# Kernel tuning notes

Measured on AMD Instinct MI355X. Metric: run time of the kernel, lower is better.

Reference implementation:

```python
"""Hybrid decoder trunk: DEPTH layers, each with four parallel causal token mixers plus a squared-ReLU MLP.

Each layer: h = RMSNorm(x); one combined projection of h gives q/k/v for four mixers
(stick-breaking attention, dilated sliding-window attention, forgetting attention,
differential attention), FoX forget logits and per-branch gate logits. Every branch output
(256 wide) is projected to D_MODEL, the branches are merged by per-channel sigmoid gates, and
one output projection is added to the residual. Then x += W_down relu(W_up RMSNorm(x))^2.
A final RMSNorm is applied. Input x: (BATCH, SEQ, D_MODEL) float32. Output: same shape.
"""
import math
import jax, jax.numpy as jnp
from jax import lax
import numpy as np

D_MODEL = 1024
BATCH = 8
SEQ = 2048
DEPTH = 2

HEAD_DIM = 64
BLOCK_Q = 128
N_SB_HEADS = 4
DIL_PATTERNS = ((128, 1), (512, 4), (2048, 16))
N_DIL_GROUPS = len(DIL_PATTERNS)
N_DIL_HEADS = 4
N_FOX_HEADS = 4
N_DIFF_HEADS = 4
DIFF_QK_DIM = HEAD_DIM // 2
N_BRANCH = 4
BRANCH_WIDTH = 4 * HEAD_DIM
D_FF = 4 * D_MODEL
RMS_EPS = 1e-6
N_ALIBI = N_DIL_GROUPS * N_DIL_HEADS + N_DIFF_HEADS

SB_W = N_SB_HEADS * HEAD_DIM
DIL_W = N_DIL_GROUPS * N_DIL_HEADS * HEAD_DIM
FOX_W = N_FOX_HEADS * HEAD_DIM
DIFF_QK_W = N_DIFF_HEADS * 2 * DIFF_QK_DIM
DIFF_V_W = N_DIFF_HEADS * HEAD_DIM
GATE_W = N_BRANCH * D_MODEL
SPLIT_SIZES = (SB_W,) * 3 + (DIL_W,) * 3 + (FOX_W,) * 3 + (N_FOX_HEADS,) + (DIFF_QK_W, DIFF_QK_W, DIFF_V_W) + (GATE_W,)
D_IN = sum(SPLIT_SIZES)
SPLIT_OFFSETS = tuple(sum(SPLIT_SIZES[:i + 1]) for i in range(len(SPLIT_SIZES) - 1))


def rms_norm(x, g):
    xf = x.astype(jnp.float32)
    y = xf * lax.rsqrt(jnp.mean(xf * xf, axis=-1, keepdims=True) + RMS_EPS)
    return (y * g.astype(jnp.float32)).astype(x.dtype)


def alibi_slopes():
    return jnp.asarray(2.0 ** (-8.0 * np.arange(1, N_ALIBI + 1) / N_ALIBI), dtype=jnp.float32)


def _stick_breaking(q_blk, k, v, dist):
    z = jnp.einsum('bqhd,bshd->bhqs', q_blk, k).astype(jnp.float32) * (HEAD_DIM ** -0.5)
    strict = dist > 0
    log_keep = jnp.where(strict, jax.nn.log_sigmoid(-z), 0.0)
    log_between = lax.cumsum(log_keep, axis=3, reverse=True) - log_keep
    a = jnp.where(strict, jnp.exp(jax.nn.log_sigmoid(z) + log_between), 0.0)
    return jnp.einsum('bhqs,bshd->bqhd', a.astype(v.dtype), v)


def _dilated(q_blk, k, v, t_idx, slopes):
    outs, lses = [], []
    for g, (window, dil) in enumerate(DIL_PATTERNS):
        dists = dil * jnp.arange(window // dil + 1)
        idx = t_idx[:, None] - dists[None, :]
        valid = idx >= 0
        idx = jnp.maximum(idx, 0)
        kg = jnp.take(k[:, :, g], idx, axis=1)
        vg = jnp.take(v[:, :, g], idx, axis=1)
        s = jnp.einsum('bqhd,bqnhd->bhqn', q_blk[:, :, g], kg).astype(jnp.float32) * (HEAD_DIM ** -0.5)
        s = s - slopes[g][:, None, None] * dists.astype(jnp.float32)
        s = jnp.where(valid, s, -jnp.inf)
        lse = jax.nn.logsumexp(s, axis=-1)
        p = jnp.exp(s - lse[..., None])
        outs.append(jnp.einsum('bhqn,bqnhd->bqhd', p.astype(v.dtype), vg))
        lses.append(lse)
    alpha = jax.nn.softmax(jnp.stack(lses, axis=0), axis=0)
    alpha = jnp.transpose(alpha, (0, 1, 3, 2))[..., None]
    return jnp.sum(alpha.astype(v.dtype) * jnp.stack(outs, axis=0), axis=0)


def _forgetting(q_blk, k, v, cum_blk, cum, dist):
    s = jnp.einsum('bqhd,bshd->bhqs', q_blk, k).astype(jnp.float32) * (HEAD_DIM ** -0.5)
    s = s + jnp.transpose(cum_blk, (0, 2, 1))[..., None] - jnp.transpose(cum, (0, 2, 1))[:, :, None, :]
    p = jax.nn.softmax(jnp.where(dist >= 0, s, -jnp.inf), axis=-1)
    return jnp.einsum('bhqs,bshd->bqhd', p.astype(v.dtype), v)


def _differential(q_blk, k, v, dist, slopes, lam):
    s = jnp.einsum('bqhcd,bshcd->bchqs', q_blk, k).astype(jnp.float32) * (DIFF_QK_DIM ** -0.5)
    s = s - slopes[:, None, None] * dist.astype(jnp.float32)
    p = jax.nn.softmax(jnp.where(dist >= 0, s, -jnp.inf), axis=-1)
    w = p[:, 0] - lam * p[:, 1]
    return jnp.einsum('bhqs,bshd->bqhd', w.astype(v.dtype), v)


def _token_mixers(h, w_in, b_forget, lam, diff_g, diff_out_scale, slopes_dil, slopes_diff):
    bsz, seq, _ = h.shape
    proj = h @ w_in
    (qa, ka, va, qb, kb, vb, qc, kc, vc, f_logit, qd, kd, vd, gate_logit) = jnp.split(proj, SPLIT_OFFSETS, axis=-1)
    qa, ka, va = (a.reshape(bsz, seq, N_SB_HEADS, HEAD_DIM) for a in (qa, ka, va))
    qb, kb, vb = (a.reshape(bsz, seq, N_DIL_GROUPS, N_DIL_HEADS, HEAD_DIM) for a in (qb, kb, vb))
    qc, kc, vc = (a.reshape(bsz, seq, N_FOX_HEADS, HEAD_DIM) for a in (qc, kc, vc))
    qd, kd = (a.reshape(bsz, seq, N_DIFF_HEADS, 2, DIFF_QK_DIM) for a in (qd, kd))
    vd = vd.reshape(bsz, seq, N_DIFF_HEADS, HEAD_DIM)
    log_f = jax.nn.log_sigmoid(f_logit.astype(jnp.float32) + b_forget.astype(jnp.float32))
    cum = jnp.cumsum(log_f, axis=1)
    s_idx = jnp.arange(seq)

    def block(q0):
        t_idx = q0 + jnp.arange(BLOCK_Q)
        dist = t_idx[:, None] - s_idx[None, :]
        sl = lambda a: lax.dynamic_slice_in_dim(a, q0, BLOCK_Q, axis=1)
        return (_stick_breaking(sl(qa), ka, va, dist),
                _dilated(sl(qb), kb, vb, t_idx, slopes_dil),
                _forgetting(sl(qc), kc, vc, sl(cum), cum, dist),
                _differential(sl(qd), kd, vd, dist, slopes_diff, lam))

    o_a, o_b, o_c, o_d = lax.map(block, jnp.arange(seq // BLOCK_Q) * BLOCK_Q)
    unblock = lambda o: jnp.moveaxis(o, 0, 1).reshape(bsz, seq, o.shape[3], o.shape[4])
    o_d = rms_norm(unblock(o_d), diff_g) * diff_out_scale
    ys = jnp.stack([unblock(o_a), unblock(o_b), unblock(o_c), o_d], axis=2)
    return ys.reshape(bsz, seq, N_BRANCH, BRANCH_WIDTH), gate_logit


def setup_inputs(seed: int = 0) -> dict:
    key = jax.random.key(seed)
    ks = jax.random.split(key, 16)
    nrm = lambda k, shape, scale: jax.random.normal(k, shape, jnp.float32) * scale
    return {
        'x': nrm(ks[0], (BATCH, SEQ, D_MODEL), 1.0),
        'mix_norm_g': 1.0 + nrm(ks[1], (DEPTH, D_MODEL), 0.05),
        'w_in': nrm(ks[2], (DEPTH, D_MODEL, D_IN), D_MODEL ** -0.5),
        'b_forget': jax.random.uniform(ks[3], (DEPTH, N_FOX_HEADS), jnp.float32, 1.0, 4.0),
        'lambda_q1': nrm(ks[4], (DEPTH, DIFF_QK_DIM), 0.1),
        'lambda_k1': nrm(ks[5], (DEPTH, DIFF_QK_DIM), 0.1),
        'lambda_q2': nrm(ks[6], (DEPTH, DIFF_QK_DIM), 0.1),
        'lambda_k2': nrm(ks[7], (DEPTH, DIFF_QK_DIM), 0.1),
        'diff_norm_g': 1.0 + nrm(ks[8], (DEPTH, HEAD_DIM), 0.05),
        'w_branch': nrm(ks[9], (DEPTH, N_BRANCH, BRANCH_WIDTH, D_MODEL), BRANCH_WIDTH ** -0.5),
        'w_out': nrm(ks[10], (DEPTH, D_MODEL, D_MODEL), D_MODEL ** -0.5),
        'mlp_norm_g': 1.0 + nrm(ks[11], (DEPTH, D_MODEL), 0.05),
        'w_up': nrm(ks[12], (DEPTH, D_MODEL, D_FF), D_MODEL ** -0.5),
        'w_down': nrm(ks[13], (DEPTH, D_FF, D_MODEL), D_FF ** -0.5),
        'final_norm_g': 1.0 + nrm(ks[14], (D_MODEL,), 0.05),
    }


def reference(x, mix_norm_g, w_in, b_forget, lambda_q1, lambda_k1, lambda_q2, lambda_k2, diff_norm_g, w_branch, w_out, mlp_norm_g, w_up, w_down, final_norm_g):
    bsz, seq, _ = x.shape
    slopes = alibi_slopes()
    n0, n1 = N_DIL_HEADS, N_DIL_HEADS + N_DIFF_HEADS
    slopes_dil = jnp.stack([slopes[:n0], slopes[n1:n1 + N_DIL_HEADS], slopes[n1 + N_DIL_HEADS:]], axis=0)
    slopes_diff = slopes[n0:n1]
    for l in range(DEPTH):
        lambda_init = 0.8 - 0.6 * math.exp(-0.3 * l)
        lam = (jnp.exp(jnp.sum(lambda_q1[l].astype(jnp.float32) * lambda_k1[l].astype(jnp.float32)))
               - jnp.exp(jnp.sum(lambda_q2[l].astype(jnp.float32) * lambda_k2[l].astype(jnp.float32))) + lambda_init)
        h = rms_norm(x, mix_norm_g[l])
        ys, gate_logit = _token_mixers(h, w_in[l], b_forget[l], lam, diff_norm_g[l], 1.0 - lambda_init, slopes_dil, slopes_diff)
        branch = jnp.einsum('bsnc,ncd->bsnd', ys, w_branch[l])
        gates = jax.nn.sigmoid(gate_logit.reshape(bsz, seq, N_BRANCH, D_MODEL))
        x = x + jnp.sum(gates * branch, axis=2) @ w_out[l]
        h = rms_norm(x, mlp_norm_g[l])
        x = x + jnp.square(jax.nn.relu(h @ w_up[l])) @ w_down[l]
    return rms_norm(x, final_norm_g)
```

## Files before the change

### kernel.hip

```cpp
#include <hip/hip_runtime.h>
#include <hip/hip_cooperative_groups.h>
#include <cstdio>
#include <cstdint>
namespace cg = cooperative_groups;

#define LAS __attribute__((address_space(3)))
typedef unsigned short bf16_t;
typedef short bf16x8 __attribute__((ext_vector_type(8)));
typedef float f32x4 __attribute__((ext_vector_type(4)));
typedef float f32x16 __attribute__((ext_vector_type(16)));
typedef unsigned u32x4 __attribute__((ext_vector_type(4)));
typedef unsigned u32x2 __attribute__((ext_vector_type(2)));
typedef float f32x2_t __attribute__((ext_vector_type(2)));
typedef __bf16 bf16x2_t __attribute__((ext_vector_type(2)));

constexpr int DM = 1024, BATCH = 8, SEQ = 2048, DEPTH = 2, TOK = BATCH * SEQ, DFF = 4096, DIN = 8708;
constexpr int HT = TOK / 2;
constexpr int NPROJ = 35 * 256;
constexpr int LDQK = 6 * 256;
constexpr int HSEQ = SEQ * 64;
constexpr float LOG2E = 1.4426950408889634f, LN2 = 0.6931471805599453f;
constexpr float RMS_EPS = 1e-6f;

constexpr size_t MiB = 1u << 20;
// ... 9 lines not shown
constexpr size_t WS_YS = 90 * MiB;
constexpr size_t WS_DILO = 106 * MiB;
constexpr size_t WS_LSE = 118 * MiB;
constexpr size_t WS_LSE2 = 118 * MiB + 512 * 1024;
constexpr size_t WS_FL = 119 * MiB + 512 * 1024;
constexpr size_t WS_QK = 120 * MiB;
constexpr size_t WS_KF = 144 * MiB;
constexpr size_t WS_VT = 168 * MiB;
constexpr size_t WS_GATE = 192 * MiB;
constexpr size_t WS_HMLP = 120 * MiB;
constexpr size_t WS_END = 256 * MiB;

constexpr int LDS_BYTES = 147456;
constexpr int NWAVES = 8;
#ifndef WGM_P1
#define WGM_P1 4
#endif
#ifndef WGM_P5
#define WGM_P5 8
#endif

__device__ __forceinline__ unsigned cvtpk(float lo, float hi) { f32x2_t v = {lo, hi}; bf16x2_t b = __builtin_convertvector(v, bf16x2_t); return __builtin_bit_cast(unsigned, b); }
__device__ __forceinline__ float bflo(unsigned w) { return __uint_as_float(w << 16); }
__device__ __forceinline__ float bfhi(unsigned w) { return __uint_as_float(w & 0xffff0000u); }
__device__ __forceinline__ float ex2(float x) { return __builtin_amdgcn_exp2f(x); }
__device__ __forceinline__ float lg2(float x) { return __builtin_amdgcn_logf(x); }
__device__ __forceinline__ float x32_sum(float v) { auto r = __builtin_amdgcn_permlane32_swap(__float_as_uint(v), __float_as_uint(v), false, false); return __uint_as_float(r[0]) + __uint_as_float(r[1]); }
__device__ __forceinline__ float x32_max(float v) { auto r = __builtin_amdgcn_permlane32_swap(__float_as_uint(v), __float_as_uint(v), false, false); return fmaxf(__uint_as_float(r[0]), __uint_as_float(r[1])); }
__device__ __forceinline__ float x32_partner(float v, int hi) { auto r = __builtin_amdgcn_permlane32_swap(__float_as_uint(v), __float_as_uint(v), false, false); return hi ? __uint_as_float(r[0]) : __uint_as_float(r[1]); }
template <int X> __device__ __forceinline__ float swz_xor(float v) { return __uint_as_float((unsigned)__builtin_amdgcn_ds_swizzle((int)__float_as_uint(v), (X << 10) | 0x1f)); }
__device__ __forceinline__ float x16_sum(float v) { return v + swz_xor<16>(v); }
__device__ __forceinline__ float wave_sum(float v) { v += swz_xor<1>(v); v += swz_xor<2>(v); v += swz_xor<4>(v); v += swz_xor<8>(v); v += swz_xor<16>(v); return x32_sum(v); }

namespace pg8 {
constexpr int BM = 256, BK = 64, HALF = 128, HTB = HALF * BK * 2, STAGE_BYTES = 8 * HTB, NXCD = 8, WGM = 8;
__host__ __device__ __forceinline__ int lds_byte(int r, int c) { const int st = (r >> 4) * 2 + (c >> 5), rr = r & 15, cc = c & 31, ob = rr * 64 + cc * 2; return st * 1024 + (ob ^ (((ob >> 9) & 1) << 5)); }
__host__ __device__ __forceinline__ void stage_rc(int b, int& R, int& C) { const int st = b / 1024, sb = b % 1024, swz = sb ^ (((sb >> 9) & 1) << 5); R = (st >> 1) * 16 + swz / 64; C = (st & 1) * 32 + (swz % 64) / 2; }
__host__ __device__ __forceinline__ int perm32(int rho) { const int n = rho >> 4, i = rho & 15; return 8 * (i >> 2) + 4 * n + (i & 3); }

struct Unit { int pm, pn, aux; };
struct Gemm { const bf16_t* A; const bf16_t* Bt; int lda, ldb, K; long a_aux, b_aux; };

struct StaticOrder {
    int nM, nN, nwg, G, c, wgm;
    __device__ void init(int M, int N, int G_, int c_, int wgm_ = WGM) { nM = M / BM; nN = N / BM; nwg = nM * nN; G = G_; c = c_; wgm = wgm_; }
    __device__ bool next(int i, Unit& u) const {
        const long L = (long)i * G + c; if (L >= nwg) return false;
        int wgid = (int)L; { const int q = nwg / NXCD, r = nwg % NXCD, xcd = wgid % NXCD, off = wgid / NXCD; wgid = (xcd < r ? xcd * (q + 1) : r * (q + 1) + (xcd - r) * q) + off; }
        const int nig = wgm * nN, gid = wgid / nig, fm = gid * wgm, gsz = (nM - fm) < wgm ? (nM - fm) : wgm;
        u.pm = fm + ((wgid % nig) % gsz); u.pn = (wgid % nig) / gsz; u.aux = 0; return true;
    }
};
struct BranchOrder {
    int c, G;
    __device__ bool next(int i, Unit& u) const { const int t = c + (i >> 1) * G; if (t >= 256) return false; const int x = t & 7, j = t >> 3; u.pm = x + 8 * (j >> 3); u.pn = j & 7; u.aux = i & 1; return true; }
};

template <class Epi, class Sched, bool ALIGN_EPI, bool HALFB = false>
__device__ __forceinline__ void gemm_phase(LAS unsigned char* lds, const Gemm g, const Sched& S, const Epi& E) {
    int tid_ = threadIdx.x; asm volatile("" : "+v"(tid_));
    const int tid = tid_, wid = __builtin_amdgcn_readfirstlane(tid >> 6), lane = tid & 63, wr = wid >> 2, wc = wid & 3, fr = lane & 15, fq = lane >> 4;
    int nt_ = g.K / BK; asm volatile("" : "+s"(nt_)); const int nt = nt_;
    unsigned voffA[2], voffB[2];
#pragma unroll
    for (int i = 0; i < 2; ++i) { int R, C; stage_rc(tid * 16 + i * 8192, R, C); const int Rb = Epi::PERM ? ((R & ~31) + perm32(R & 31)) : R;
        voffA[i] = (unsigned)(R * g.lda + C) * 2u; voffB[i] = (unsigned)(Rb * g.ldb + C) * 2u; }
    const size_t kstep = (size_t)(BK * 2);
    const size_t hstepA = (size_t)HALF * g.lda * 2, hstepB = (size_t)HALF * g.ldb * 2;
    const size_t tstepA = 2 * hstepA, tstepB = 2 * hstepB;
    const unsigned ldsw = (unsigned)wid * 1024u;
    const int aoff = lds_byte(wr * 64 + fr, fq * 8), boff = lds_byte(wc * 32 + fr, fq * 8);
#define PG8_SA(b, h) (((b) * 2 + (h)) * HTB)
#define PG8_SB(b, h) ((4 + (b) * 2 + (h)) * HTB)
#define PG8_STAGE(bufoff, gbase, voff) do { _Pragma("unroll") for (int _i = 0; _i < 2; ++_i) \
        __builtin_amdgcn_global_load_lds((const unsigned*)((const char*)(gbase) + (voff)[_i]), (LAS unsigned*)(lds + (bufoff) + ldsw + _i * 8192), 16, 0, 0); } while (0)
#define PG8_LDA(dst, b, h) do { _Pragma("unroll") for (int m = 0; m < 4; ++m) _Pragma("unroll") for (int k = 0; k < 2; ++k) dst[m][k] = *(const LAS bf16x8*)(lds + PG8_SA(b, h) + aoff + m * 2048 + k * 1024); } while (0)
#define PG8_LDB(dst, b, h) do { _Pragma("unroll") for (int n = 0; n < 2; ++n) _Pragma("unroll") for (int k = 0; k < 2; ++k) dst[n][k] = *(const LAS bf16x8*)(lds + PG8_SB(b, h) + boff + n * 2048 + k * 1024); } while (0)
#define PG8_MMA(ai, bj, At, Bt) do { __builtin_amdgcn_s_setprio(1); _Pragma("unroll") for (int m = 0; m < 4; ++m) _Pragma("unroll") for (int n = 0; n < 2; ++n) _Pragma("unroll") for (int k = 0; k < 2; ++k) \
        acc[ai][bj][m][n] = __builtin_amdgcn_mfma_f32_16x16x32_bf16(Bt[n][k], At[m][k], acc[ai][bj][m][n], 0, 0, 0); __builtin_amdgcn_s_setprio(0); } while (0)
#define PG8_MMA2(ai) do { if constexpr (HALFB) { if (lo) { PG8_MMA(ai, 0, At, B0); } else { PG8_MMA(ai, 1, At, B1); } } else { PG8_MMA(ai, 0, At, B0); PG8_MMA(ai, 1, At, B1); } } while (0)
#define PG8_WAIT_V(n) asm volatile("s_waitcnt vmcnt(" #n ")" ::: "memory")
#define PG8_WAIT_L(n) asm volatile("s_waitcnt lgkmcnt(" #n ")" ::: "memory")
#define PG8_BAR __builtin_amdgcn_s_barrier()
#define PG8_SCHED __builtin_amdgcn_sched_barrier(0)
#define PG8_UA(u) ((const char*)g.A + (size_t)(u).pm * tstepA + (size_t)(u).aux * (size_t)g.a_aux)
#define PG8_UB(u) ((const char*)g.Bt + (size_t)(u).pn * tstepB + (size_t)(u).aux * (size_t)g.b_aux)
    Unit cur, nxt; int ui = 0;
    if (!S.next(0, cur)) return;
    f32x4 acc[2][2][4][2];
#pragma unroll
    for (int a = 0; a < 2; ++a)
#pragma unroll
        for (int b = 0; b < 2; ++b)
// ... 57 lines not shown
#undef PG8_SCHED
#undef PG8_UA
#undef PG8_UB
}

__device__ __forceinline__ float row_rstd(const float* ssq, int row, int fq) {
    const f32x4 a = *(const f32x4*)(ssq + (size_t)row * 16 + 4 * fq);
    float s = (a[0] + a[1]) + (a[2] + a[3]);
    s = x16_sum(s); s = x32_sum(s);
    return __builtin_amdgcn_rsqf(s * (1.0f / DM) + RMS_EPS);
}
__device__ __forceinline__ int pos16(int o) { return 8 * ((o >> 2) & 1) + 4 * (o >> 3) + (o & 3); }

struct EpiProj {
    static constexpr bool PERM = true;
    const float* ssq; int row_base; bf16_t* QK; bf16_t* KF; bf16_t* VT; float* FL; bf16_t* GATE;
    __device__ __forceinline__ void operator()(const f32x4 (&acc)[2][2][4][2], const Unit& u, int wr, int wc, int fr, int fq) const {
        const int pn = u.pn;
        const int lrow0 = u.pm * BM + wr * 64 + fr;
        float rs[2][4];
#pragma unroll
        for (int ai = 0; ai < 2; ++ai)
#pragma unroll
            for (int m = 0; m < 4; ++m) rs[ai][m] = row_rstd(ssq, row_base + lrow0 + ai * HALF + m * 16, fq);
        const int cin = wc * 32 + 8 * fq;
        if (pn >= 19) {
#pragma unroll
            for (int ai = 0; ai < 2; ++ai)
#pragma unroll
                for (int m = 0; m < 4; ++m) { const int lrow = lrow0 + ai * HALF + m * 16; const float s = rs[ai][m];
#pragma unroll
                    for (int bj = 0; bj < 2; ++bj) { const f32x4 v0 = acc[ai][bj][m][0] * s, v1 = acc[ai][bj][m][1] * s;
                        u32x4 w; w.x = cvtpk(v0[0], v0[1]); w.y = cvtpk(v0[2], v0[3]); w.z = cvtpk(v1[0], v1[1]); w.w = cvtpk(v1[2], v1[3]);
                        *(u32x4*)(GATE + (size_t)lrow * 4096 + (pn - 19) * 256 + bj * HALF + cin) = w; } }
        } else if (pn == 18) {
            if (wc == 0 && fq == 0) {
#pragma unroll
                for (int ai = 0; ai < 2; ++ai)
#pragma unroll
                    for (int m = 0; m < 4; ++m) { const int lrow = lrow0 + ai * HALF + m * 16; *(f32x4*)(FL + (size_t)lrow * 4) = acc[ai][0][m][0] * rs[ai][m]; }
            }
        } else if (pn == 2 || (pn >= 9 && pn <= 11) || pn == 14 || pn == 17) {
            int vhb, rsh;
            if (pn == 2) { vhb = 0; rsh = 0; } else if (pn == 14) { vhb = 16; rsh = 0; } else if (pn == 17) { vhb = 20; rsh = 0; } else { const int gI = pn - 9; vhb = 4 + 4 * gI; rsh = 2 * gI; }
            const int slsh = 11 - rsh, rmask = (1 << rsh) - 1;
#pragma unroll
            for (int ai = 0; ai < 2; ++ai)
#pragma unroll
                for (int m = 0; m < 4; ++m) { const int lrow = lrow0 + ai * HALF + m * 16; const float s = rs[ai][m];
                    const int bl = lrow >> 11, t = lrow & (SEQ - 1); int p = ((t & rmask) << slsh) + (t >> rsh); p = (p & ~15) | pos16(p & 15);
                    const int kb = p >> 5, q = p & 31;
                    bf16_t* base = VT + (size_t)(bl * 24 + vhb) * HSEQ + (size_t)kb * 2048 + (q >> 4) * 512 + ((q >> 3) & 1) * 256 + (q & 7);
#pragma unroll
                    for (int bj = 0; bj < 2; ++bj) { const int c0 = bj * HALF + cin;
                        bf16_t* bp = base + (size_t)(c0 >> 6) * HSEQ + ((c0 >> 5) & 1) * 1024 + (c0 & 31) * 8;
                        const f32x4 v0 = acc[ai][bj][m][0] * s, v1 = acc[ai][bj][m][1] * s;
                        const unsigned w0 = cvtpk(v0[0], v0[1]), w1 = cvtpk(v0[2], v0[3]), w2 = cvtpk(v1[0], v1[1]), w3 = cvtpk(v1[2], v1[3]);
                        bp[0 * 8] = (bf16_t)(w0 & 0xffff); bp[1 * 8] = (bf16_t)(w0 >> 16); bp[2 * 8] = (bf16_t)(w1 & 0xffff); bp[3 * 8] = (bf16_t)(w1 >> 16);
                        bp[4 * 8] = (bf16_t)(w2 & 0xffff); bp[5 * 8] = (bf16_t)(w2 >> 16); bp[6 * 8] = (bf16_t)(w3 & 0xffff); bp[7 * 8] = (bf16_t)(w3 >> 16); } }
        } else {
            const bool isK = (pn == 1) || (pn >= 6 && pn <= 8) || pn == 13 || pn == 16;
            int slot = 0, khb = 0, rsh = 0;
            if (pn <= 1) { slot = 0; khb = 0; } else if (pn <= 8) { const int gI = (pn - 3) % 3; rsh = 2 * gI; slot = 1 + gI; khb = 4 + 4 * gI; } else if (pn <= 13) { slot = 4; khb = 16; } else { slot = 5; khb = 20; }
            const int slsh = 11 - rsh, rmask = (1 << rsh) - 1;
#pragma unroll
            for (int ai = 0; ai < 2; ++ai)
#pragma unroll
                for (int m = 0; m < 4; ++m) { const int lrow = lrow0 + ai * HALF + m * 16; const float s = rs[ai][m];
                    const int bl = lrow >> 11, t = lrow & (SEQ - 1); const int p = ((t & rmask) << slsh) + (t >> rsh);
#pragma unroll
                    for (int bj = 0; bj < 2; ++bj) { const f32x4 v0 = acc[ai][bj][m][0] * s, v1 = acc[ai][bj][m][1] * s;
                        u32x4 w; w.x = cvtpk(v0[0], v0[1]); w.y = cvtpk(v0[2], v0[3]); w.z = cvtpk(v1[0], v1[1]); w.w = cvtpk(v1[2], v1[3]);
                        const int c0 = bj * HALF + cin;
                        if (isK) { const int dcol = c0 & 63;
                            *(u32x4*)(KF + (size_t)(bl * 24 + khb + (c0 >> 6)) * HSEQ + (size_t)(p >> 5) * 2048 + (dcol >> 4) * 512 + (((dcol >> 3) & 1) * 32 + (p & 31)) * 8) = w; }
                        else *(u32x4*)(QK + (size_t)(bl * SEQ + p) * LDQK + slot * 256 + c0) = w; } }
        }
    }
};

struct EpiBranch {
    static constexpr bool PERM = true;
    const bf16_t* GATE; bf16_t* MERGED; int row_base;
    __device__ __forceinline__ static float sg(float g) { return __builtin_amdgcn_rcpf(1.0f + ex2(-g * LOG2E)); }
    __device__ __forceinline__ static u32x4 mix(const u32x4 ga, const u32x4 gb, const u32x4 ow, const f32x4 a0, const f32x4 a1, const f32x4 b0, const f32x4 b1) {
        const float o0 = sg(bflo(ga.x)) * a0[0] + sg(bflo(gb.x)) * b0[0] + bflo(ow.x), o1 = sg(bfhi(ga.x)) * a0[1] + sg(bfhi(gb.x)) * b0[1] + bfhi(ow.x);
        const float o2 = sg(bflo(ga.y)) * a0[2] + sg(bflo(gb.y)) * b0[2] + bflo(ow.y), o3 = sg(bfhi(ga.y)) * a0[3] + sg(bfhi(gb.y)) * b0[3] + bfhi(ow.y);
        const float o4 = sg(bflo(ga.z)) * a1[0] + sg(bflo(gb.z)) * b1[0] + bflo(ow.z), o5 = sg(bfhi(ga.z)) * a1[1] + sg(bfhi(gb.z)) * b1[1] + bfhi(ow.z);
        const float o6 = sg(bflo(ga.w)) * a1[2] + sg(bflo(gb.w)) * b1[2] + bflo(ow.w), o7 = sg(bfhi(ga.w)) * a1[3] + sg(bfhi(gb.w)) * b1[3] + bfhi(ow.w);
        u32x4 w; w.x = cvtpk(o0, o1); w.y = cvtpk(o2, o3); w.z = cvtpk(o4, o5); w.w = cvtpk(o6, o7); return w;
    }
    __device__ __forceinline__ void operator()(const f32x4 (&acc)[2][2][4][2], const Unit& u, int wr, int wc, int fr, int fq) const {
        const int p = u.aux; const int lrow0 = u.pm * BM + wr * 64 + fr; const int d0 = u.pn * 128 + wc * 32 + 8 * fq;
        const bf16_t* gbase = GATE + (size_t)lrow0 * 4096 + (2 * p) * 1024 + d0; bf16_t* mbase = MERGED + (size_t)(row_base + lrow0) * DM + d0;
        const u32x4 zero = {0u, 0u, 0u, 0u};
#pragma unroll
        for (int ai = 0; ai < 2; ++ai)
#pragma unroll
            for (int mp = 0; mp < 2; ++mp) {
                u32x4 ga[2], gb[2], ow[2];
#pragma unroll
                for (int mm = 0; mm < 2; ++mm) { const size_t ro = (size_t)(ai * HALF + (2 * mp + mm) * 16);
                    ga[mm] = *(const u32x4*)(gbase + ro * 4096); gb[mm] = *(const u32x4*)(gbase + ro * 4096 + 1024);
                    ow[mm] = zero; if (p > 0) ow[mm] = *(const u32x4*)(mbase + ro * DM); }
#pragma unroll
                for (int mm = 0; mm < 2; ++mm) { const int m = 2 * mp + mm; const size_t ro = (size_t)(ai * HALF + m * 16);
                    *(u32x4*)(mbase + ro * DM) = mix(ga[mm], gb[mm], ow[mm], acc[ai][0][m][0], acc[ai][0][m][1], acc[ai][1][m][0], acc[ai][1][m][1]); }
                asm volatile("" ::: "memory");
            }
    }
};

struct EpiResid {
    static constexpr bool PERM = true;
    const float* Xin; float* X; bf16_t* XB; float* ssq;
    __device__ __forceinline__ void operator()(const f32x4 (&acc)[2][2][4][2], const Unit& u, int wr, int wc, int fr, int fq) const {
        const int row0 = u.pm * BM + wr * 64 + fr; const int col0 = u.pn * BM + wc * 32 + 8 * fq;
#pragma unroll
        for (int ai = 0; ai < 2; ++ai)
#pragma unroll
            for (int m = 0; m < 4; ++m) { const int row = row0 + ai * HALF + m * 16; float sq = 0.f;
#pragma unroll
                for (int bj = 0; bj < 2; ++bj) { const int col = col0 + bj * HALF; f32x4* xp = (f32x4*)(X + (size_t)row * DM + col); const f32x4* xi = (const f32x4*)(Xin + (size_t)row * DM + col);
                    const f32x4 x0 = xi[0] + acc[ai][bj][m][0], x1 = xi[1] + acc[ai][bj][m][1];
                    xp[0] = x0; xp[1] = x1;
                    u32x4 w; w.x = cvtpk(x0[0], x0[1]); w.y = cvtpk(x0[2], x0[3]); w.z = cvtpk(x1[0], x1[1]); w.w = cvtpk(x1[2], x1[3]);
                    *(u32x4*)(XB + (size_t)row * DM + col) = w;
                    sq += (x0[0] * x0[0] + x0[1] * x0[1]) + (x0[2] * x0[2] + x0[3] * x0[3]) + (x1[0] * x1[0] + x1[1] * x1[1]) + (x1[2] * x1[2] + x1[3] * x1[3]); }
                sq = x16_sum(sq); sq = x32_sum(sq);
                if (fq == 0) ssq[(size_t)row * 16 + u.pn * 4 + wc] = sq; if (m & 1) asm volatile("" ::: "memory"); }
    }
};

struct EpiFinal {
    static constexpr bool PERM = true;
    const float* X; float* out; float* ssq; const float* gfin; unsigned* cnt;
    __device__ __forceinline__ void operator()(f32x4 (&acc)[2][2][4][2], const Unit& u, int wr, int wc, int fr, int fq) const {
        const int row0 = u.pm * BM + wr * 64 + fr; const int col0 = u.pn * BM + wc * 32 + 8 * fq;
#pragma unroll
        for (int ai = 0; ai < 2; ++ai)
#pragma unroll
            for (int m = 0; m < 4; ++m) { const int row = row0 + ai * HALF + m * 16; float sq = 0.f;
// ... 272 lines not shown
        R += total;
        const bf16x8 pf0 = pack8(s, 0), pf1 = pack8(s, 8);
        o0 = MFMA32(cv.v[0], pf0, o0); o0 = MFMA32(cv.v[1], pf1, o0); o1 = MFMA32(cv.v[2], pf0, o1); o1 = MFMA32(cv.v[3], pf1, o1);
        if (__all(R < -150.0f)) break;
    }
}

#define XB_TMO      128
#define XB_XCNT(j)  (256  + 64 * (j))
#define XB_XSUB(j)  (1280 + 64 * (j))
#define XB_XGEN(j)  (2304 + 64 * (j))
#define XB_TOP      3328
#define XB_TOPGEN   3392
#define XCD_BAR_WORDS 3456
#define XB_SPIN_CAP (1u << 18)
__device__ __forceinline__ unsigned xb_ld(unsigned* p)              { return __hip_atomic_load(p, __ATOMIC_RELAXED, __HIP_MEMORY_SCOPE_AGENT); }
__device__ __forceinline__ unsigned xb_add(unsigned* p, unsigned v) { return __hip_atomic_fetch_add(p, v, __ATOMIC_RELAXED, __HIP_MEMORY_SCOPE_AGENT); }
__device__ __forceinline__ unsigned xb_xcc_id() { return (unsigned)__builtin_amdgcn_s_getreg((3 << 11) | 20) & 0xFu; }
#define XB_SPIN(cond, bar) do { unsigned _sp = 0; while (cond) { __builtin_amdgcn_s_sleep(1); \
    if ((++_sp & 255u) == 0u) { if (xb_ld(&(bar)[XB_TMO])) break; if (_sp > XB_SPIN_CAP) { atomicAdd(&(bar)[XB_TMO], 1u); break; } } } } while (0)
__device__ __forceinline__ void xcd_barrier_complete(unsigned* bar, unsigned x, unsigned& nloc, unsigned& nx) {
    const unsigned G = gridDim.x * gridDim.y * gridDim.z;
    unsigned sum, cnt, mine, sp = 0u;
    for (;;) {
        sum = 0u; cnt = 0u; mine = 0u;
#pragma unroll
        for (unsigned j = 0; j < 16; ++j) { const unsigned c = xb_ld(&bar[XB_XCNT(j)]); sum += c; cnt += (c > 0u) ? 1u : 0u; mine = (j == x) ? c : mine; }
        if (sum == G) break;
        __builtin_amdgcn_s_sleep(1);
        if ((++sp & 255u) == 0u) { if (xb_ld(&bar[XB_TMO])) break; if (sp > XB_SPIN_CAP) { atomicAdd(&bar[XB_TMO], 1u); break; } }
    }
    nloc = mine > 0u ? mine : 1u; nx = cnt > 0u ? cnt : 1u;
}
__device__ __forceinline__ void xcd_barrier(unsigned* bar, volatile LAS unsigned* st) {
    asm volatile("s_waitcnt vmcnt(0)" ::: "memory");
    __syncthreads();
    if (threadIdx.x == 0) {
        const unsigned x = xb_xcc_id();
        __builtin_amdgcn_s_waitcnt(0);
        unsigned nloc = st[0], nx = st[1];
        if (nloc == 0u) { xcd_barrier_complete(bar, x, nloc, nx); st[0] = nloc; st[1] = nx; }
        const unsigned old = xb_add(&bar[XB_XSUB(x)], 1u);
        const unsigned gen = old / nloc;
        if (old + 1u == (gen + 1u) * nloc) {
            __builtin_amdgcn_fence(__ATOMIC_RELEASE, "agent");
            asm volatile("s_waitcnt vmcnt(0)" ::: "memory");
            const unsigned og = xb_add(&bar[XB_TOP], 1u);
            const unsigned tg = og / nx;
            if (og + 1u == (tg + 1u) * nx) xb_add(&bar[XB_TOPGEN], 1u);
            else XB_SPIN(xb_ld(&bar[XB_TOPGEN]) == tg, bar);
            __builtin_amdgcn_fence(__ATOMIC_ACQUIRE, "agent");
            xb_add(&bar[XB_XGEN(x)], 1u);
            asm volatile("s_waitcnt vmcnt(0)" ::: "memory");
        } else {
            XB_SPIN(xb_ld(&bar[XB_XGEN(x)]) == gen, bar);
            __builtin_amdgcn_fence(__ATOMIC_ACQUIRE, "agent");
            asm volatile("s_waitcnt vmcnt(0)" ::: "memory");
        }
    }
    __syncthreads();
}
constexpr int MISC_OFF = 131072 + 320;

struct Params {
    const float* x; const float* mix_g; const float* w_in; const float* b_forget; const float* lq1; const float* lk1; const float* lq2; const float* lk2;
    const float* diff_g; const float* w_branch; const float* w_out; const float* mlp_g; const float* w_up; const float* w_down; const float* final_g;
    float* out; unsigned char* ws;
};

#ifndef REP_P1
#define REP_P1 1
#endif
#ifndef REP_P2
#define REP_P2 1
#endif
#ifndef REP_P3
#define REP_P3 1
#endif
#ifndef REP_P5
#define REP_P5 1
#endif
#ifndef REP_SYNC
#define REP_SYNC 1
#endif
#ifndef REP_CONV
#define REP_CONV 1
#endif
#define GSYNC() do { for (int rs_ = 0; rs_ < REP_SYNC; ++rs_) { KParamsPtr pb_ = OPQ_PP(); xcd_barrier((unsigned*)(pb_->ws + WS_CTL) + CW_BAR, (volatile LAS unsigned*)(lds + MISC_OFF)); } } while (0)
#define OPQ_TID() ({ int t_ = threadIdx.x; asm volatile("" : "+v"(t_)); t_; })
typedef const __attribute__((address_space(4))) Params* KParamsPtr;
#define OPQ_PP() ({ KParamsPtr p_ = (KParamsPtr)__builtin_amdgcn_kernarg_segment_ptr(); asm volatile("" : "+s"(p_)); p_; })
#define PHASE_VARS() const int tid = OPQ_TID(); const int lane = tid & 63, wave = __builtin_amdgcn_readfirstlane(tid >> 6); const int G = gridDim.x, bx = blockIdx.x; \
    const int gw = bx * NWAVES + wave, NGW = G * NWAVES; KParamsPtr PP = OPQ_PP(); unsigned char* ws = PP->ws; LAS float* scr = (LAS float*)(lds + wave * 16384); (void)lane; (void)gw; (void)NGW; (void)ws; (void)scr; (void)G; (void)bx; (void)PP

__global__ void __launch_bounds__(NWAVES * 64, 2) fwd_mega(Params P) {
    extern __shared__ __attribute__((aligned(16))) unsigned char lds_raw[];
    LAS unsigned char* lds = (LAS unsigned char*)lds_raw;
    cg::grid_group grid = cg::this_grid();
    { KParamsPtr pz = OPQ_PP(); if (pz->ws == nullptr) grid.sync(); }
    { const int t0 = OPQ_TID(); if (t0 < 64) ((LAS unsigned*)(lds + 131072))[t0 + 64] = 0u; __syncthreads();
      if (t0 == 0) { KParamsPtr p0 = OPQ_PP(); (void)xb_add((unsigned*)(p0->ws + WS_CTL) + CW_BAR + XB_XCNT(xb_xcc_id()), 1u); } }

    {
        PHASE_VARS();
        bf16_t* XB = (bf16_t*)(ws + WS_XB); float* SSQ = (float*)(ws + WS_SSQ);
        for (int row = gw; row < TOK; row += NGW) {
            const f32x4* xr = (const f32x4*)(PP->x + (size_t)row * DM) + lane;
            unsigned long long* o8 = (unsigned long long*)(XB + (size_t)row * DM) + lane;
            float s = 0.f;
#pragma unroll
            for (int j = 0; j < 4; ++j) { const f32x4 v = xr[64 * j]; s += (v[0] * v[0] + v[1] * v[1]) + (v[2] * v[2] + v[3] * v[3]);
                o8[64 * j] = (unsigned long long)cvtpk(v[0], v[1]) | ((unsigned long long)cvtpk(v[2], v[3]) << 32); }
            s = wave_sum(s);
            if (lane < 16) SSQ[(size_t)row * 16 + lane] = (lane == 0) ? s : 0.f;
        }
    }

    for (int layer = 0; layer < DEPTH; ++layer) {
        for (int rep = 0; rep < REP_CONV; ++rep) {
            PHASE_VARS();
            bf16_t* WIN = (bf16_t*)(ws + WS_WIN); bf16_t* WB = (bf16_t*)(ws + WS_WB); bf16_t* WOUT = (bf16_t*)(ws + WS_WOUT);
            const float* w_in = PP->w_in + (size_t)layer * DM * DIN; const float* mg = PP->mix_g + (size_t)layer * DM;
            const float* wb = PP->w_branch + (size_t)layer * 4 * 256 * DM; const float* wo = PP->w_out + (size_t)layer * DM * DM;
            constexpr int I_IN = (DM / 64) * (NPROJ / 32), I_B = (256 / 64) * (DM / 32), I_O = (DM / 64) * (DM / 32);
            for (int it = gw; it < I_IN + 4 * I_B + I_O; it += NGW) {
                int r = it;
                if (r < I_IN) { transpose_item<1>(w_in, DM, NPROJ, DIN, mg, WIN, scr, r, lane); continue; } r -= I_IN;
                if (r < 4 * I_B) { const int n = r / I_B; branch_item(wb + (size_t)n * 256 * DM, n, WB, scr, r % I_B, lane); continue; } r -= 4 * I_B;
                transpose_item<0>(wo, DM, DM, DM, nullptr, WOUT, scr, r, lane);
            }
        }
        GSYNC();

        for (int half = 0; half < 2; ++half) {
#ifndef NO_P1
            for (int rep = 0; rep < REP_P1; ++rep) {
                PHASE_VARS();
                const int rb = half * HT;
                pg8::Gemm g{(const bf16_t*)(ws + WS_XB) + (size_t)rb * DM, (const bf16_t*)(ws + WS_WIN), DM, DM, DM, 0, 0};
                pg8::StaticOrder S; S.init(HT, NPROJ, G, bx, WGM_P1);
                pg8::EpiProj E{(const float*)(ws + WS_SSQ), rb, (bf16_t*)(ws + WS_QK), (bf16_t*)(ws + WS_KF), (bf16_t*)(ws + WS_VT), (float*)(ws + WS_FL), (bf16_t*)(ws + WS_GATE)};
                pg8::gemm_phase<pg8::EpiProj, pg8::StaticOrder, true>(lds, g, S, E);
            }
#endif
            GSYNC();
#ifndef NO_P2
            for (int rep = 0; rep < REP_P2; ++rep) {
                PHASE_VARS();
                unsigned* ctr = (unsigned*)(ws + WS_CTL) + 64 + 512 * (layer * 2 + half + 4 * rep);
                const int xq = bx & 7;
                ctr += 64 * xq;
                for (;;) {
                    int li = 0; if (lane == 0) li = (int)atomicAdd(ctr, 1u); li = __builtin_amdgcn_readfirstlane(li);
                    if (li >= 800) break;
                    int idx;
                    if (li < 288) { const int row = li / 6, hl = li - row * 6; idx = row * 48 + (xq + 8 * hl); }
                    else if (li < 416) { const int i = li - 288; idx = 2304 + ((63 - (i & 63)) << 4) + (xq + 8 * (i >> 6)); }
                    else { const int i = li - 416; idx = 3328 + (xq + 8 * (i >> 6)) * 64 + (i & 63); }
                    int lane_u = lane; asm volatile("" : "+v"(lane_u));
                    const int lane = lane_u, r32 = lane & 31, hi = lane >> 5;
                    KParamsPtr PU = OPQ_PP(); unsigned char* wsu = PU->ws;
                    bf16_t* YS = (bf16_t*)(wsu + WS_YS); bf16_t* DILO = (bf16_t*)(wsu + WS_DILO); float* LSE = (float*)(wsu + WS_LSE); const float* FL = (const float*)(wsu + WS_FL);
                    const bf16_t* QK = (const bf16_t*)(wsu + WS_QK); const bf16_t* KF = (const bf16_t*)(wsu + WS_KF); const bf16_t* VT = (const bf16_t*)(wsu + WS_VT);
                    if (idx < 2304) {
                        const int j = idx / 48, e = idx - j * 48, type3 = e >> 4, bh = e & 15, b = bh >> 2, h = bh & 3;
                        int Q, chunk; if (j < 32) { Q = 31 - (j >> 1); chunk = j & 1; } else { Q = 47 - j; chunk = 0; }
                        int kb_lo = 0, kb_hi = 2 * Q + 1;
                        if (Q >= 16) { if (chunk == 0) kb_hi = Q; else kb_lo = Q + 1; }
                        const size_t rowb = (size_t)b * SEQ;
                        bf16_t* SCRB = (bf16_t*)(wsu + WS_MERGED) + (size_t)(half * HT) * DM;
                        float* LSE2 = (float*)(wsu + WS_LSE2);
                        f32x16 o[2][2]; float m[2], l[2]; int slot;
                        if (type3 == 2) {
                            LAS float* cl = scr;
                            const float bf = PP->b_forget[layer * 4 + h];
// ... 82 lines not shown
                    }
                    const float* ls = LSE2 + (size_t)row * 24 + h * 6;
                    const u32x2 f0 = *(const u32x2*)(YS + (size_t)row * DM + 512 + 4 * lane), a0 = *(const u32x2*)(YS + (size_t)row * DM + 768 + 4 * lane);
                    const u32x2 b0 = *(const u32x2*)(SCRB + (size_t)2 * HT * 256 + (size_t)row * 256 + 4 * lane);
                    float fv[4] = {bflo(f0.x), bfhi(f0.x), bflo(f0.y), bfhi(f0.y)}, av[4] = {bflo(a0.x), bfhi(a0.x), bflo(a0.y), bfhi(a0.y)}, bv[4] = {bflo(b0.x), bfhi(b0.x), bflo(b0.y), bfhi(b0.y)};
                    if (split) {
                        const u32x2 f1 = *(const u32x2*)(SCRB + (size_t)row * 256 + 4 * lane), a1 = *(const u32x2*)(SCRB + (size_t)1 * HT * 256 + (size_t)row * 256 + 4 * lane), b1 = *(const u32x2*)(SCRB + (size_t)3 * HT * 256 + (size_t)row * 256 + 4 * lane);
                        const float lf0 = ls[0], lf1 = ls[1], la0 = ls[2], la1 = ls[3], lb0 = ls[4], lb1 = ls[5];
                        { const float mx = fmaxf(lf0, lf1), e0 = ex2(lf0 - mx), e1 = ex2(lf1 - mx), inv = 1.0f / (e0 + e1), w0 = e0 * inv, w1 = e1 * inv;
                          fv[0] = w0 * fv[0] + w1 * bflo(f1.x); fv[1] = w0 * fv[1] + w1 * bfhi(f1.x); fv[2] = w0 * fv[2] + w1 * bflo(f1.y); fv[3] = w0 * fv[3] + w1 * bfhi(f1.y); }
                        { const float mx = fmaxf(la0, la1), e0 = ex2(la0 - mx), e1 = ex2(la1 - mx), inv = 1.0f / (e0 + e1), w0 = e0 * inv, w1 = e1 * inv;
                          av[0] = w0 * av[0] + w1 * bflo(a1.x); av[1] = w0 * av[1] + w1 * bfhi(a1.x); av[2] = w0 * av[2] + w1 * bflo(a1.y); av[3] = w0 * av[3] + w1 * bfhi(a1.y); }
                        { const float mx = fmaxf(lb0, lb1), e0 = ex2(lb0 - mx), e1 = ex2(lb1 - mx), inv = 1.0f / (e0 + e1), w0 = e0 * inv, w1 = e1 * inv;
                          bv[0] = w0 * bv[0] + w1 * bflo(b1.x); bv[1] = w0 * bv[1] + w1 * bfhi(b1.x); bv[2] = w0 * bv[2] + w1 * bflo(b1.y); bv[3] = w0 * bv[3] + w1 * bfhi(b1.y); }
                        u32x2 fo; fo.x = cvtpk(fv[0], fv[1]); fo.y = cvtpk(fv[2], fv[3]);
                        *(u32x2*)(YS + (size_t)row * DM + 512 + 4 * lane) = fo;
                    }
                    float dv[4]; float ss = 0.f;
#pragma unroll
                    for (int i = 0; i < 4; ++i) { dv[i] = av[i] - lam * bv[i]; ss += dv[i] * dv[i]; }
                    ss += swz_xor<1>(ss); ss += swz_xor<2>(ss); ss += swz_xor<4>(ss); ss += swz_xor<8>(ss);
                    const float rn = __builtin_amdgcn_rsqf(ss * (1.0f / 64.0f) + RMS_EPS) * (1.0f - lam_init);
                    u32x2 dout; dout.x = cvtpk(dv[0] * rn * dgv[0], dv[1] * rn * dgv[1]); dout.y = cvtpk(dv[2] * rn * dgv[2], dv[3] * rn * dgv[3]);
                    *(u32x2*)(YS + (size_t)row * DM + 768 + 4 * lane) = dout;
                }
            }
            GSYNC();
#ifndef NO_P3
            for (int rep = 0; rep < REP_P3; ++rep) {
                PHASE_VARS();
                pg8::Gemm g{(const bf16_t*)(ws + WS_YS), (const bf16_t*)(ws + WS_WB), DM, 512, 512, 512 * 2, (long)8 * 256 * 512 * 2};
                pg8::BranchOrder S{bx, G};
                pg8::EpiBranch E{(const bf16_t*)(ws + WS_GATE), (bf16_t*)(ws + WS_MERGED), half * HT};
                pg8::gemm_phase<pg8::EpiBranch, pg8::BranchOrder, true, true>(lds, g, S, E);
            }
#endif
            GSYNC();
        }
#ifndef NO_P4
        for (int rep = 0; rep < REP_CONV; ++rep) {
            PHASE_VARS();
            bf16_t* WUP = (bf16_t*)(ws + WS_WUP); bf16_t* WDN = (bf16_t*)(ws + WS_WDN);
            const float* wu = PP->w_up + (size_t)layer * DM * DFF; const float* wd = PP->w_down + (size_t)layer * DFF * DM; const float* mg = PP->mlp_g + (size_t)layer * DM;
            constexpr int I_U = (DM / 64) * (DFF / 32), I_D = (DFF / 64) * (DM / 32);
            for (int it = gw; it < I_U + I_D; it += NGW) {
                if (it < I_U) transpose_item<0>(wu, DM, DFF, DFF, mg, WUP, scr, it, lane);
                else transpose_item<0>(wd, DFF, DM, DM, nullptr, WDN, scr, it - I_U, lane);
            }
            __syncthreads();
        }
        {
            PHASE_VARS();
            pg8::Gemm g{(const bf16_t*)(ws + WS_MERGED), (const bf16_t*)(ws + WS_WOUT), DM, DM, DM, 0, 0};
            pg8::StaticOrder S; S.init(TOK, DM, G, bx);
            pg8::EpiResid E{(layer == 0) ? PP->x : (const float*)PP->out, PP->out, (bf16_t*)(ws + WS_XB), (float*)(ws + WS_SSQ)};
            pg8::gemm_phase<pg8::EpiResid, pg8::StaticOrder, false>(lds, g, S, E);
        }
#endif
        GSYNC();
#ifndef NO_P5
        for (int rep = 0; rep < REP_P5; ++rep) {
            PHASE_VARS();
            pg8::Gemm g{(const bf16_t*)(ws + WS_XB), (const bf16_t*)(ws + WS_WUP), DM, DM, DM, 0, 0};
            pg8::StaticOrder S; S.init(TOK, DFF, G, bx, WGM_P5);
            pg8::EpiUp E{(const float*)(ws + WS_SSQ), (bf16_t*)(ws + WS_HMLP)};
            pg8::gemm_phase<pg8::EpiUp, pg8::StaticOrder, true>(lds, g, S, E);
        }
#endif
        GSYNC();
#ifndef NO_P6
        {
            PHASE_VARS();
            pg8::Gemm g{(const bf16_t*)(ws + WS_HMLP), (const bf16_t*)(ws + WS_WDN), DFF, DFF, DFF, 0, 0};
            pg8::StaticOrder S; S.init(TOK, DM, G, bx);
            if (layer == DEPTH - 1 && G == 256) {
                pg8::EpiFinal E{(const float*)PP->out, PP->out, (float*)(ws + WS_SSQ), PP->final_g, (unsigned*)(ws + WS_CTL) + CW_PANEL};
                pg8::gemm_phase<pg8::EpiFinal, pg8::StaticOrder, true>(lds, g, S, E);
            } else {
                pg8::EpiResid E{(const float*)PP->out, PP->out, (bf16_t*)(ws + WS_XB), (float*)(ws + WS_SSQ)};
                pg8::gemm_phase<pg8::EpiResid, pg8::StaticOrder, false>(lds, g, S, E);
            }
        }
#endif
        if (layer < DEPTH - 1 || gridDim.x != 256) GSYNC();
    }
    if (gridDim.x != 256)
    {
        PHASE_VARS();
        float* X = PP->out;
        for (int row = gw; row < TOK; row += NGW) {
            f32x4* xo = (f32x4*)(X + (size_t)row * DM) + lane; const f32x4* gp = (const f32x4*)PP->final_g + lane;
            f32x4 v[4]; float s = 0.f;
#pragma unroll
            for (int j = 0; j < 4; ++j) { v[j] = xo[64 * j]; s += (v[j][0] * v[j][0] + v[j][1] * v[j][1]) + (v[j][2] * v[j][2] + v[j][3] * v[j][3]); }
            const float rstd = __builtin_amdgcn_rsqf(wave_sum(s) * (1.0f / DM) + RMS_EPS);
#pragma unroll
            for (int j = 0; j < 4; ++j) xo[64 * j] = v[j] * rstd * gp[64 * j];
        }
    }
}

extern "C" void kernel_launch(void* const* d_in, const int* in_sizes, int n_in, void* d_out, int out_size, void* d_ws, size_t ws_size, hipStream_t stream) {
    static int grid = 0;
    if (grid == 0) {
        if (n_in != 15 || in_sizes[0] != TOK * DM || out_size != TOK * DM || ws_size < WS_END) { fprintf(stderr, "kernel_launch: unexpected shapes / workspace (n_in %d, ws %zu)\n", n_in, ws_size); grid = -1; return; }
        int dev = 0, cus = 0, per_cu = 0;
        hipGetDevice(&dev); hipDeviceGetAttribute(&cus, hipDeviceAttributeMultiprocessorCount, dev);
        hipFuncSetAttribute((const void*)fwd_mega, hipFuncAttributeMaxDynamicSharedMemorySize, LDS_BYTES);
        hipOccupancyMaxActiveBlocksPerMultiprocessor(&per_cu, (const void*)fwd_mega, NWAVES * 64, LDS_BYTES);
        (void)hipGetLastError();
        if (per_cu < 1) per_cu = 1;
        grid = cus;
        if (grid > 256) grid = 256;
// ... 15 lines not shown
```

Measured before the change: 1.930 ms.

## Store gate logits in fragment-major tiles and derive thread ids from wave index

The projection epilogue now writes gate logits in a tiled, fragment-major layout, so each lane's 16-byte gate vector sits contiguously per tile. The branch-merge epilogue can then read gates with dense coalesced loads instead of 4096-strided row gathers, and it issues loads per m-fragment without the old mp pairing. Thread ids are rebuilt from a readfirstlane wave index plus mbcnt lane id, which keeps the wave id scalar, and the branch GEMM turns off the HALFB template option. The risks are that every other gate reader must agree with the new layout, and that the changed load batching may expose more latency.

```diff
diff --git a/kernel.hip b/kernel.hip
--- a/kernel.hip
+++ b/kernel.hip
@@ -65,6 +65,7 @@
 __device__ __forceinline__ float x16_sum(float v) { return v + swz_xor<16>(v); }
 __device__ __forceinline__ float wave_sum(float v) { v += swz_xor<1>(v); v += swz_xor<2>(v); v += swz_xor<4>(v); v += swz_xor<8>(v); v += swz_xor<16>(v); return x32_sum(v); }
 
+__device__ __forceinline__ int lane_id_hw() { return (int)__builtin_amdgcn_mbcnt_hi(~0u, __builtin_amdgcn_mbcnt_lo(~0u, 0u)); }
 namespace pg8 {
 constexpr int BM = 256, BK = 64, HALF = 128, HTB = HALF * BK * 2, STAGE_BYTES = 8 * HTB, NXCD = 8, WGM = 8;
 __host__ __device__ __forceinline__ int lds_byte(int r, int c) { const int st = (r >> 4) * 2 + (c >> 5), rr = r & 15, cc = c & 31, ob = rr * 64 + cc * 2; return st * 1024 + (ob ^ (((ob >> 9) & 1) << 5)); }
@@ -90,8 +91,8 @@
 };
 
 template <class Epi, class Sched, bool ALIGN_EPI, bool HALFB = false>
-__device__ __forceinline__ void gemm_phase(LAS unsigned char* lds, const Gemm g, const Sched& S, const Epi& E) {
-    int tid_ = threadIdx.x; asm volatile("" : "+v"(tid_));
+__device__ __forceinline__ void gemm_phase(LAS unsigned char* lds, const Gemm g, const Sched& S, const Epi& E, int wave_k) {
+    int tid_ = wave_k * 64 + lane_id_hw(); asm volatile("" : "+v"(tid_));
     const int tid = tid_, wid = __builtin_amdgcn_readfirstlane(tid >> 6), lane = tid & 63, wr = wid >> 2, wc = wid & 3, fr = lane & 15, fq = lane >> 4;
     int nt_ = g.K / BK; asm volatile("" : "+s"(nt_)); const int nt = nt_;
     unsigned voffA[2], voffB[2];
@@ -215,7 +216,7 @@
 #pragma unroll
                     for (int bj = 0; bj < 2; ++bj) { const f32x4 v0 = acc[ai][bj][m][0] * s, v1 = acc[ai][bj][m][1] * s;
                         u32x4 w; w.x = cvtpk(v0[0], v0[1]); w.y = cvtpk(v0[2], v0[3]); w.z = cvtpk(v1[0], v1[1]); w.w = cvtpk(v1[2], v1[3]);
-                        *(u32x4*)(GATE + (size_t)lrow * 4096 + (pn - 19) * 256 + bj * HALF + cin) = w; } }
+                        *(u32x4*)(GATE + ((size_t)((u.pm * 32 + (pn - 19) * 2 + bj) * 2 + ai) * 4 + m) * 4096 + ((wr * 4 + wc) * 64 + fr + 16 * fq) * 8) = w; } }
         } else if (pn == 18) {
             if (wc == 0 && fq == 0) {
 #pragma unroll
@@ -275,22 +276,21 @@
     }
     __device__ __forceinline__ void operator()(const f32x4 (&acc)[2][2][4][2], const Unit& u, int wr, int wc, int fr, int fq) const {
         const int p = u.aux; const int lrow0 = u.pm * BM + wr * 64 + fr; const int d0 = u.pn * 128 + wc * 32 + 8 * fq;
-        const bf16_t* gbase = GATE + (size_t)lrow0 * 4096 + (2 * p) * 1024 + d0; bf16_t* mbase = MERGED + (size_t)(row_base + lrow0) * DM + d0;
+        int fr_ = fr; asm volatile("" : "+v"(fr_));
+        const bf16_t* gbase = GATE + (size_t)(u.pm * 32 + (2 * p) * 8 + u.pn) * 8 * 4096 + ((wr * 4 + wc) * 64 + fr_ + 16 * fq) * 8;
+        bf16_t* mbase = MERGED + (size_t)(row_base + lrow0) * DM + d0;
         const u32x4 zero = {0u, 0u, 0u, 0u};
 #pragma unroll
-        for (int ai = 0; ai < 2; ++ai)
-#pragma unroll
-            for (int mp = 0; mp < 2; ++mp) {
-                u32x4 ga[2], gb[2], ow[2];
-#pragma unroll
-                for (int mm = 0; mm < 2; ++mm) { const size_t ro = (size_t)(ai * HALF + (2 * mp + mm) * 16);
-                    ga[mm] = *(const u32x4*)(gbase + ro * 4096); gb[mm] = *(const u32x4*)(gbase + ro * 4096 + 1024);
-                    ow[mm] = zero; if (p > 0) ow[mm] = *(const u32x4*)(mbase + ro * DM); }
-#pragma unroll
-                for (int mm = 0; mm < 2; ++mm) { const int m = 2 * mp + mm; const size_t ro = (size_t)(ai * HALF + m * 16);
-                    *(u32x4*)(mbase + ro * DM) = mix(ga[mm], gb[mm], ow[mm], acc[ai][0][m][0], acc[ai][0][m][1], acc[ai][1][m][0], acc[ai][1][m][1]); }
-                asm volatile("" ::: "memory");
+        for (int ai = 0; ai < 2; ++ai) {
+#pragma unroll
+            for (int m = 0; m < 4; ++m) {
+                const size_t ro = (size_t)(ai * HALF + m * 16);
+                const u32x4 ga = *(const u32x4*)(gbase + (size_t)(ai * 4 + m) * 4096), gb = *(const u32x4*)(gbase + (size_t)(ai * 4 + m) * 4096 + (size_t)8 * 8 * 4096);
+                u32x4 ow = zero; if (p > 0) ow = *(const u32x4*)(mbase + ro * DM);
+                *(u32x4*)(mbase + ro * DM) = mix(ga, gb, ow, acc[ai][0][m][0], acc[ai][0][m][1], acc[ai][1][m][0], acc[ai][1][m][1]);
+                if (m & 1) asm volatile("" ::: "memory");
             }
+        }
     }
 };
 
@@ -629,10 +629,10 @@
     }
     nloc = mine > 0u ? mine : 1u; nx = cnt > 0u ? cnt : 1u;
 }
-__device__ __forceinline__ void xcd_barrier(unsigned* bar, volatile LAS unsigned* st) {
+__device__ __forceinline__ void xcd_barrier(unsigned* bar, volatile LAS unsigned* st, int wave_k) {
     asm volatile("s_waitcnt vmcnt(0)" ::: "memory");
     __syncthreads();
-    if (threadIdx.x == 0) {
+    if (wave_k == 0 && lane_id_hw() == 0) {
         const unsigned x = xb_xcc_id();
         __builtin_amdgcn_s_waitcnt(0);
         unsigned nloc = st[0], nx = st[1];
@@ -683,8 +683,8 @@
 #ifndef REP_CONV
 #define REP_CONV 1
 #endif
-#define GSYNC() do { for (int rs_ = 0; rs_ < REP_SYNC; ++rs_) { KParamsPtr pb_ = OPQ_PP(); xcd_barrier((unsigned*)(pb_->ws + WS_CTL) + CW_BAR, (volatile LAS unsigned*)(lds + MISC_OFF)); } } while (0)
-#define OPQ_TID() ({ int t_ = threadIdx.x; asm volatile("" : "+v"(t_)); t_; })
+#define GSYNC() do { for (int rs_ = 0; rs_ < REP_SYNC; ++rs_) { KParamsPtr pb_ = OPQ_PP(); xcd_barrier((unsigned*)(pb_->ws + WS_CTL) + CW_BAR, (volatile LAS unsigned*)(lds + MISC_OFF), wave_k); } } while (0)
+#define OPQ_TID() ({ int t_ = wave_k * 64 + lane_id_hw(); asm volatile("" : "+v"(t_)); t_; })
 typedef const __attribute__((address_space(4))) Params* KParamsPtr;
 #define OPQ_PP() ({ KParamsPtr p_ = (KParamsPtr)__builtin_amdgcn_kernarg_segment_ptr(); asm volatile("" : "+s"(p_)); p_; })
 #define PHASE_VARS() const int tid = OPQ_TID(); const int lane = tid & 63, wave = __builtin_amdgcn_readfirstlane(tid >> 6); const int G = gridDim.x, bx = blockIdx.x; \
@@ -694,6 +694,7 @@
     extern __shared__ __attribute__((aligned(16))) unsigned char lds_raw[];
     LAS unsigned char* lds = (LAS unsigned char*)lds_raw;
     cg::grid_group grid = cg::this_grid();
+    const int wave_k = __builtin_amdgcn_readfirstlane((int)(threadIdx.x >> 6));
     { KParamsPtr pz = OPQ_PP(); if (pz->ws == nullptr) grid.sync(); }
     { const int t0 = OPQ_TID(); if (t0 < 64) ((LAS unsigned*)(lds + 131072))[t0 + 64] = 0u; __syncthreads();
       if (t0 == 0) { KParamsPtr p0 = OPQ_PP(); (void)xb_add((unsigned*)(p0->ws + WS_CTL) + CW_BAR + XB_XCNT(xb_xcc_id()), 1u); } }
@@ -737,7 +738,7 @@
                 pg8::Gemm g{(const bf16_t*)(ws + WS_XB) + (size_t)rb * DM, (const bf16_t*)(ws + WS_WIN), DM, DM, DM, 0, 0};
                 pg8::StaticOrder S; S.init(HT, NPROJ, G, bx, WGM_P1);
                 pg8::EpiProj E{(const float*)(ws + WS_SSQ), rb, (bf16_t*)(ws + WS_QK), (bf16_t*)(ws + WS_KF), (bf16_t*)(ws + WS_VT), (float*)(ws + WS_FL), (bf16_t*)(ws + WS_GATE)};
-                pg8::gemm_phase<pg8::EpiProj, pg8::StaticOrder, true>(lds, g, S, E);
+                pg8::gemm_phase<pg8::EpiProj, pg8::StaticOrder, true>(lds, g, S, E, wave_k);
             }
 #endif
             GSYNC();
@@ -886,7 +887,7 @@
                 pg8::Gemm g{(const bf16_t*)(ws + WS_YS), (const bf16_t*)(ws + WS_WB), DM, 512, 512, 512 * 2, (long)8 * 256 * 512 * 2};
                 pg8::BranchOrder S{bx, G};
                 pg8::EpiBranch E{(const bf16_t*)(ws + WS_GATE), (bf16_t*)(ws + WS_MERGED), half * HT};
-                pg8::gemm_phase<pg8::EpiBranch, pg8::BranchOrder, true, true>(lds, g, S, E);
+                pg8::gemm_phase<pg8::EpiBranch, pg8::BranchOrder, true, false>(lds, g, S, E, wave_k);
             }
 #endif
             GSYNC();
@@ -908,7 +909,7 @@
             pg8::Gemm g{(const bf16_t*)(ws + WS_MERGED), (const bf16_t*)(ws + WS_WOUT), DM, DM, DM, 0, 0};
             pg8::StaticOrder S; S.init(TOK, DM, G, bx);
             pg8::EpiResid E{(layer == 0) ? PP->x : (const float*)PP->out, PP->out, (bf16_t*)(ws + WS_XB), (float*)(ws + WS_SSQ)};
-            pg8::gemm_phase<pg8::EpiResid, pg8::StaticOrder, false>(lds, g, S, E);
+            pg8::gemm_phase<pg8::EpiResid, pg8::StaticOrder, false>(lds, g, S, E, wave_k);
         }
 #endif
         GSYNC();
@@ -918,7 +919,7 @@
             pg8::Gemm g{(const bf16_t*)(ws + WS_XB), (const bf16_t*)(ws + WS_WUP), DM, DM, DM, 0, 0};
             pg8::StaticOrder S; S.init(TOK, DFF, G, bx, WGM_P5);
             pg8::EpiUp E{(const float*)(ws + WS_SSQ), (bf16_t*)(ws + WS_HMLP)};
-            pg8::gemm_phase<pg8::EpiUp, pg8::StaticOrder, true>(lds, g, S, E);
+            pg8::gemm_phase<pg8::EpiUp, pg8::StaticOrder, true>(lds, g, S, E, wave_k);
         }
 #endif
         GSYNC();
@@ -929,10 +930,10 @@
             pg8::StaticOrder S; S.init(TOK, DM, G, bx);
             if (layer == DEPTH - 1 && G == 256) {
                 pg8::EpiFinal E{(const float*)PP->out, PP->out, (float*)(ws + WS_SSQ), PP->final_g, (unsigned*)(ws + WS_CTL) + CW_PANEL};
-                pg8::gemm_phase<pg8::EpiFinal, pg8::StaticOrder, true>(lds, g, S, E);
+                pg8::gemm_phase<pg8::EpiFinal, pg8::StaticOrder, true>(lds, g, S, E, wave_k);
             } else {
                 pg8::EpiResid E{(const float*)PP->out, PP->out, (bf16_t*)(ws + WS_XB), (float*)(ws + WS_SSQ)};
-                pg8::gemm_phase<pg8::EpiResid, pg8::StaticOrder, false>(lds, g, S, E);
+                pg8::gemm_phase<pg8::EpiResid, pg8::StaticOrder, false>(lds, g, S, E, wave_k);
             }
         }
 #endif
```

After: 1.902 ms. No clear change (-1.5%).
